# Kernel tuning notes

Measured on AMD Instinct MI355X. Metric: run time of the kernel, lower is better.

The kernel has to match this reference:

```python
"""Hybrid bidirectional encoder trunk: DEPTH layers of parallel head groups (grouped-query attention with qk-RMSNorm and 2-D axial rotary | differential attention with partial rotary), dense SwiGLU FFN, adaLN shift/scale/gate conditioning, and a final conditioned RMSNorm.
The same parameter arrays are applied to two request groups.
Inputs: x_prompt (BATCH, SEQ, D_MODEL), x_sample (DEC_BATCH, DEC_SEQ, D_MODEL), c_prompt (BATCH, D_MODEL), c_sample (DEC_BATCH, D_MODEL); per-layer weights stacked on a leading DEPTH axis.
Outputs: (y_prompt (BATCH, SEQ, D_MODEL), y_sample (DEC_BATCH, DEC_SEQ, D_MODEL)).
"""
import math
import jax, jax.numpy as jnp
from jax import lax

D_MODEL = 1024
BATCH = 2
SEQ = 16384
DEPTH = 2
DEC_BATCH = 1
DEC_SEQ = 16384

HEAD_DIM = 64
A_HEADS = 8
A_KV_HEADS = 2
A_GROUP = A_HEADS // A_KV_HEADS
B_HEADS = 4
B_V_DIM = 2 * HEAD_DIM
A_WIDTH = A_HEADS * HEAD_DIM
B_WIDTH = B_HEADS * B_V_DIM
MIX_WIDTH = A_WIDTH + B_WIDTH
A_Q = A_HEADS * HEAD_DIM
A_KV = A_KV_HEADS * HEAD_DIM
B_QK = B_HEADS * 2 * HEAD_DIM
B_V = B_HEADS * B_V_DIM
IN_WIDTH = A_Q + 2 * A_KV + 2 * B_QK + B_V
SPLIT_POINTS = (A_Q, A_Q + A_KV, A_Q + 2 * A_KV, A_Q + 2 * A_KV + B_QK, A_Q + 2 * A_KV + 2 * B_QK)
D_FF = -(-8 * D_MODEL // (3 * 256)) * 256
GRID_W = 64
AXIAL_THETA = 10000.0
ROPE_THETA = 500000.0
PARTIAL_ROT = HEAD_DIM // 4
Q_BLOCK = 128
NORM_EPS = 1e-6


def rms_norm(x, g):
    xf = x.astype(jnp.float32)
    y = xf * lax.rsqrt(jnp.mean(xf * xf, axis=-1, keepdims=True) + NORM_EPS)
    return (y * g.astype(jnp.float32)).astype(x.dtype)


def rope_tables(pos, dim, theta):
    inv = 1.0 / (theta ** (jnp.arange(0, dim, 2, dtype=jnp.float32) / dim))
    ang = pos.astype(jnp.float32)[:, None] * inv[None, :]
    return (jnp.cos(ang), jnp.sin(ang))


def rotate(x, cos, sin):
    half = x.shape[-1] // 2
    xf = x.astype(jnp.float32)
    x1, x2 = xf[..., :half], xf[..., half:]
    c = cos[:, None, :]
    s = sin[:, None, :]
    return jnp.concatenate([x1 * c - x2 * s, x1 * s + x2 * c], axis=-1).astype(x.dtype)


def axial_rope(x, tabs):
    cos_r, sin_r, cos_c, sin_c = tabs
    half = HEAD_DIM // 2
    return jnp.concatenate([rotate(x[..., :half], cos_r, sin_r), rotate(x[..., half:], cos_c, sin_c)], axis=-1)


def partial_rope(x, cos, sin):
    return jnp.concatenate([rotate(x[..., :PARTIAL_ROT], cos, sin), x[..., PARTIAL_ROT:]], axis=-1)


def sweep_query_blocks(fn, qs):
    b, s = qs[0].shape[:2]
    nb = s // Q_BLOCK
    blocks = tuple(jnp.moveaxis(q.reshape((b, nb, Q_BLOCK) + q.shape[2:]), 1, 0) for q in qs)
    out = lax.map(fn, blocks)
    out = jnp.moveaxis(out, 0, 1)
    return out.reshape((b, s) + out.shape[3:])


def gqa_attention(q, k, v):
    scale = HEAD_DIM ** -0.5

    def block(qs):
        (qb,) = qs
        sc = jnp.einsum("bqkgd,bskd->bkgqs", qb, k).astype(jnp.float32) * scale
        p = jax.nn.softmax(sc, axis=-1).astype(v.dtype)
        return jnp.einsum("bkgqs,bskd->bqkgd", p, v)

    return sweep_query_blocks(block, (q,))


def diff_attention(q1, q2, k1, k2, v, lam):
    scale = HEAD_DIM ** -0.5

    def block(qs):
        q1b, q2b = qs
        s1 = jnp.einsum("bqhd,bshd->bhqs", q1b, k1).astype(jnp.float32) * scale
        s2 = jnp.einsum("bqhd,bshd->bhqs", q2b, k2).astype(jnp.float32) * scale
        p = (jax.nn.softmax(s1, axis=-1) - lam * jax.nn.softmax(s2, axis=-1)).astype(v.dtype)
        return jnp.einsum("bhqs,bshe->bqhe", p, v)

    return sweep_query_blocks(block, (q1, q2))


def encoder_layer(x, c_act, tabs_axial, tabs_partial, layer_idx, w_ada, b_ada, g_mix, w_in, g_q_a, g_k_a,
                  lam_q1, lam_k1, lam_q2, lam_k2, g_subln, w_out, g_ffn, w_gate_up, w_down):
    b, s, _ = x.shape
    mod = (c_act @ w_ada + b_ada)[:, None, :]
    sh1, sc1, gt1, sh2, sc2, gt2 = jnp.split(mod, 6, axis=-1)

    h = rms_norm(x, g_mix) * (1.0 + sc1) + sh1
    proj = h @ w_in
    qa, ka, va, qb, kb, vb = jnp.split(proj, SPLIT_POINTS, axis=-1)

    qa = axial_rope(rms_norm(qa.reshape(b, s, A_HEADS, HEAD_DIM), g_q_a), tabs_axial)
    qa = qa.reshape(b, s, A_KV_HEADS, A_GROUP, HEAD_DIM)
    ka = axial_rope(rms_norm(ka.reshape(b, s, A_KV_HEADS, HEAD_DIM), g_k_a), tabs_axial)
    va = va.reshape(b, s, A_KV_HEADS, HEAD_DIM)
    o_a = gqa_attention(qa, ka, va).reshape(b, s, A_WIDTH)

    cos_p, sin_p = tabs_partial
    qb = partial_rope(qb.reshape(b, s, B_HEADS * 2, HEAD_DIM), cos_p, sin_p).reshape(b, s, B_HEADS, 2, HEAD_DIM)
    kb = partial_rope(kb.reshape(b, s, B_HEADS * 2, HEAD_DIM), cos_p, sin_p).reshape(b, s, B_HEADS, 2, HEAD_DIM)
    vb = vb.reshape(b, s, B_HEADS, B_V_DIM)
    lam_init = 0.8 - 0.6 * math.exp(-0.3 * layer_idx)
    lam = (jnp.exp(jnp.sum(lam_q1.astype(jnp.float32) * lam_k1.astype(jnp.float32)))
           - jnp.exp(jnp.sum(lam_q2.astype(jnp.float32) * lam_k2.astype(jnp.float32))) + lam_init)
    o_b = diff_attention(qb[..., 0, :], qb[..., 1, :], kb[..., 0, :], kb[..., 1, :], vb, lam)
    o_b = (rms_norm(o_b, g_subln) * (1.0 - lam_init)).reshape(b, s, B_WIDTH)

    mixed = jnp.concatenate([o_a, o_b], axis=-1) @ w_out
    x = x + gt1 * mixed

    h = rms_norm(x, g_ffn) * (1.0 + sc2) + sh2
    gate, up = jnp.split(h @ w_gate_up, 2, axis=-1)
    x = x + gt2 * ((jax.nn.silu(gate) * up) @ w_down)
    return x


def run_trunk(x, c, w_ada, b_ada, g_mix, w_in, g_q_a, g_k_a, lam_q1, lam_k1, lam_q2, lam_k2, g_subln,
              w_out, g_ffn, w_gate_up, w_down, w_ada_final, b_ada_final, g_final):
    n = x.shape[1]
    rows = n // GRID_W
    row_idx = jnp.repeat(jnp.arange(rows), GRID_W)
    col_idx = jnp.tile(jnp.arange(GRID_W), rows)
    tabs_axial = rope_tables(row_idx, HEAD_DIM // 2, AXIAL_THETA) + rope_tables(col_idx, HEAD_DIM // 2, AXIAL_THETA)
    tabs_partial = rope_tables(jnp.arange(n), PARTIAL_ROT, ROPE_THETA)
    c_act = jax.nn.silu(c)
    for l in range(DEPTH):
        x = encoder_layer(x, c_act, tabs_axial, tabs_partial, l, w_ada[l], b_ada[l], g_mix[l], w_in[l],
                          g_q_a[l], g_k_a[l], lam_q1[l], lam_k1[l], lam_q2[l], lam_k2[l], g_subln[l],
                          w_out[l], g_ffn[l], w_gate_up[l], w_down[l])
    mod = (c_act @ w_ada_final + b_ada_final)[:, None, :]
    shift, scale = jnp.split(mod, 2, axis=-1)
    return rms_norm(x, g_final) * (1.0 + scale) + shift


def setup_inputs(seed: int = 0) -> dict:
    key = jax.random.key(seed)
    ks = jax.random.split(key, 24)
    f32 = jnp.float32
    nrm = lambda k, shape, s: jax.random.normal(k, shape, f32) * s
    return {
        "x_prompt": nrm(ks[0], (BATCH, SEQ, D_MODEL), 1.0),
        "x_sample": nrm(ks[1], (DEC_BATCH, DEC_SEQ, D_MODEL), 1.0),
        "c_prompt": nrm(ks[2], (BATCH, D_MODEL), 1.0),
        "c_sample": nrm(ks[3], (DEC_BATCH, D_MODEL), 1.0),
        "w_ada": nrm(ks[4], (DEPTH, D_MODEL, 6 * D_MODEL), 0.5 * D_MODEL ** -0.5),
        "b_ada": nrm(ks[5], (DEPTH, 6 * D_MODEL), 0.02),
        "g_mix": 1.0 + nrm(ks[6], (DEPTH, D_MODEL), 0.05),
        "w_in": nrm(ks[7], (DEPTH, D_MODEL, IN_WIDTH), D_MODEL ** -0.5),
        "g_q_a": 1.0 + nrm(ks[8], (DEPTH, HEAD_DIM), 0.05),
        "g_k_a": 1.0 + nrm(ks[9], (DEPTH, HEAD_DIM), 0.05),
        "lam_q1": nrm(ks[10], (DEPTH, HEAD_DIM), 0.1),
        "lam_k1": nrm(ks[11], (DEPTH, HEAD_DIM), 0.1),
        "lam_q2": nrm(ks[12], (DEPTH, HEAD_DIM), 0.1),
        "lam_k2": nrm(ks[13], (DEPTH, HEAD_DIM), 0.1),
        "g_subln": 1.0 + nrm(ks[14], (DEPTH, B_V_DIM), 0.05),
        "w_out": nrm(ks[15], (DEPTH, MIX_WIDTH, D_MODEL), MIX_WIDTH ** -0.5),
        "g_ffn": 1.0 + nrm(ks[16], (DEPTH, D_MODEL), 0.05),
        "w_gate_up": nrm(ks[17], (DEPTH, D_MODEL, 2 * D_FF), D_MODEL ** -0.5),
        "w_down": nrm(ks[18], (DEPTH, D_FF, D_MODEL), D_FF ** -0.5),
        "w_ada_final": nrm(ks[19], (D_MODEL, 2 * D_MODEL), 0.5 * D_MODEL ** -0.5),
        "b_ada_final": nrm(ks[20], (2 * D_MODEL,), 0.02),
        "g_final": 1.0 + nrm(ks[21], (D_MODEL,), 0.05),
    }


def reference(x_prompt, x_sample, c_prompt, c_sample, w_ada, b_ada, g_mix, w_in, g_q_a, g_k_a,
              lam_q1, lam_k1, lam_q2, lam_k2, g_subln, w_out, g_ffn, w_gate_up, w_down,
              w_ada_final, b_ada_final, g_final):
    y_prompt = run_trunk(x_prompt, c_prompt, w_ada, b_ada, g_mix, w_in, g_q_a, g_k_a, lam_q1, lam_k1,
                         lam_q2, lam_k2, g_subln, w_out, g_ffn, w_gate_up, w_down,
                         w_ada_final, b_ada_final, g_final)
    y_sample = run_trunk(x_sample, c_sample, w_ada, b_ada, g_mix, w_in, g_q_a, g_k_a, lam_q1, lam_k1,
                         lam_q2, lam_k2, g_subln, w_out, g_ffn, w_gate_up, w_down,
                         w_ada_final, b_ada_final, g_final)
    return (y_prompt, y_sample)
```

## Files before the change

### kernel.hip

```cpp
#include <hip/hip_runtime.h>
#include <hip/hip_cooperative_groups.h>
#include <cstdio>
#include <cstdint>
#include <cmath>
namespace cg = cooperative_groups;
namespace pg8 {
#define PG8_LAS __attribute__((address_space(3)))
typedef unsigned short bf16_t;
typedef short bf16x8 __attribute__((ext_vector_type(8)));
typedef float f32x4 __attribute__((ext_vector_type(4)));
typedef unsigned u32x4 __attribute__((ext_vector_type(4)));
constexpr int BM = 256, BK = 64, HALF = 128, HTB = HALF * BK * 2  , STAGE_BYTES = 8 * HTB, NXCD = 8, WGM = 8;

__host__ __device__ __forceinline__ int lds_byte(int r, int c) { const int st = (r >> 4) * 2 + (c >> 5), rr = r & 15, cc = c & 31, ob = rr * 64 + cc * 2; return st * 1024 + (ob ^ (((ob >> 9) & 1) << 5)); }
__host__ __device__ __forceinline__ void stage_rc(int b, int& R, int& C) { const int st = b / 1024, sb = b % 1024, swz = sb ^ (((sb >> 9) & 1) << 5); R = (st >> 1) * 16 + swz / 64; C = (st & 1) * 32 + (swz % 64) / 2; }
__host__ __device__ __forceinline__ int perm32(int rho) { const int n = rho >> 4, i = rho & 15; return 8 * (i >> 2) + 4 * n + (i & 3); }

struct Unit { int pm, pn; };
struct Gemm { const bf16_t* A; const bf16_t* Bt; int M, N, K; };

struct StaticOrder {
    int nM, nN, nwg, G, c;
    __host__ __device__ void init(int M, int N, int G_, int c_) { nM = M / BM; nN = N / BM; nwg = nM * nN; G = G_; c = c_; }
    __host__ __device__ bool next(int i, Unit& u) const {
// ... 506 lines not shown
}
__device__ __forceinline__ void kload2(bf16x8*kf,lds_cptr kp,int j){ kf[2*j]=*(const __attribute__((address_space(3))) bf16x8*)(kp+j*2048); kf[2*j+1]=*(const __attribute__((address_space(3))) bf16x8*)(kp+j*2048+512); }
__device__ __forceinline__ s16x4 vtr(lds_cptr p){ return __builtin_bit_cast(s16x4,__builtin_amdgcn_ds_read_tr16_b64_v4i16((__attribute__((address_space(3))) v4i16_t*)p)); }
__device__ __forceinline__ float rowmax(const f32x16&p0,const f32x16&p1){
  float a=max3f(p0[0],p0[1],p1[0]),b=max3f(p0[2],p0[3],p1[1]);a=max3f(a,p1[2],p1[3]);
  #pragma unroll
  for(int r=4;r<16;r+=4){a=max3f(a,p0[r],p0[r+1]);b=max3f(b,p0[r+2],p0[r+3]);a=max3f(a,p1[r],p1[r+1]);b=max3f(b,p1[r+2],p1[r+3]);}
  const float m=max2f(a,b);
  auto rr=__builtin_amdgcn_permlane32_swap(__float_as_uint(m),__float_as_uint(m),false,false);
  return max2f(__uint_as_float(rr[0]),__uint_as_float(rr[1]));
}
__device__ __forceinline__ void pv(f32x16*o,int vb,bf16x8 pa0,bf16x8 pa1,bf16x8 pa2,bf16x8 pa3){
  #pragma unroll
  for(int d0=0;d0<4;++d0){s16x4 lo[4],hi[4];
    #pragma unroll
    for(int ks=0;ks<4;++ks){
      asm volatile("ds_read_b64_tr_b16 %0,%1 offset:%c2":"=&v"(lo[ks]):"v"(vb),"i"(d0*4096+ks*1024):"memory");
      asm volatile("ds_read_b64_tr_b16 %0,%1 offset:%c2":"=&v"(hi[ks]):"v"(vb),"i"(d0*4096+ks*1024+512):"memory");}
    asm volatile("s_waitcnt lgkmcnt(0)":::"memory");SBAR();
    #define PK(k) (bf16x8){lo[k][0],lo[k][1],lo[k][2],lo[k][3],hi[k][0],hi[k][1],hi[k][2],hi[k][3]}
    o[d0]=__builtin_amdgcn_mfma_f32_32x32x16_bf16(pa0,PK(0),o[d0],0,0,0);
    o[d0]=__builtin_amdgcn_mfma_f32_32x32x16_bf16(pa1,PK(1),o[d0],0,0,0);
    o[d0]=__builtin_amdgcn_mfma_f32_32x32x16_bf16(pa2,PK(2),o[d0],0,0,0);
    o[d0]=__builtin_amdgcn_mfma_f32_32x32x16_bf16(pa3,PK(3),o[d0],0,0,0);
    #undef PK
  }
}

#ifndef ATTN_STORE16
#define ATTN_STORE16(p,v) (*(u32x4*)(p)=(v))
#endif
template<int THRL,bool FIXED> __device__ __forceinline__ void attn_unit(int qb,const bf16*Qp,const bf16*__restrict__ Kh,const bf16*__restrict__ Vh,bf16*Op,int PO,char*shm){
  int tid_=threadIdx.x; asm volatile("":"+v"(tid_)); const int tid=tid_,lane=tid&63,r32=lane&31,hi=lane>>5; const int wid=__builtin_amdgcn_readfirstlane(tid>>6);
  const int q0=qb*QB;
  const bf16*Qw=Qp+(long)(q0+wid*QBLK)*PQ;
  const unsigned lds0=(unsigned)(uintptr_t)shm;
  float*wsf=(float*)(shm+LDS_WS)+wid*64;
  const bf16*ksrc=Kh+(long)lane*PQ+wid*8;
  const bf16*vsrc=Vh+(long)(16*(wid&3)+(lane>>2))*PQ+(wid>>2)*32+(lane&3)*8;
  const unsigned kdst=lds0+LDS_K+wid*1024, vdst=lds0+LDS_V+wid*1024;
  #define DMA_K(t,slot) glds16(ksrc+(long)(t)*KVBLK*PQ,(unsigned)__builtin_amdgcn_readfirstlane(kdst+(slot)))
  #define VSL(t) ((((t))&3)*VSLOTB)
  #define DMA_V(t,slot) do{ glds16(vsrc+(long)(t)*KVBLK*PQ,(unsigned)__builtin_amdgcn_readfirstlane(vdst+(slot))); glds16(vsrc+(long)(t)*KVBLK*PQ+64,(unsigned)__builtin_amdgcn_readfirstlane(vdst+(slot)+8192)); }while(0)
  const int vb0=(int)(lds0+LDS_V)+((lane>>4)&1)*32+(lane&3)*8+(4*hi+((lane&15)>>2))*64;
  const char*Kbase=shm+LDS_K; bf16x8 kf[8];
  const lds_cptr shm3=(lds_cptr)shm; const lds_cptr kp0=shm3+LDS_K+hi*1024+r32*16; const lds_cptr vp0=shm3+LDS_V+((lane>>4)&1)*32+(lane&3)*8+(4*hi+((lane&15)>>2))*64;
  constexpr int NT=SEQ/KVBLK;
  DMA_K(0,0);DMA_V(0,VSL(0));DMA_K(1,SLOTB);DMA_V(1,VSL(1));
  bf16x8 qr[4];
  #pragma unroll
  for(int d0=0;d0<4;++d0)qr[d0]=*reinterpret_cast<const bf16x8*>(&Qw[(long)r32*PQ+d0*16+hi*8]);
  float mhat=0.f,l_reg=0.f;f32x16 o[4];o[0]=f32x16{};o[1]=f32x16{};o[2]=f32x16{};o[3]=f32x16{};f32x16 negm=f32x16{};asm volatile("":"+v"(negm));
  #define CMASK(P0,P1,t) do{}while(0)
  bool resc=false;
  #define START(P0,P1) do{ const float rm=rowmax(P0,P1); resc=false; \
    { const float dl=rm; mhat=fadd_s(mhat,dl); \
      _Pragma("unroll") for(int r=0;r<16;++r){P0[r]=fsub_s(P0[r],dl);P1[r]=fsub_s(P1[r],dl);} \
      _Pragma("unroll") for(int r=0;r<16;++r)negm[r]=-mhat; asm volatile("":"+v"(negm)); } \
    _Pragma("unroll") for(int r=0;r<16;++r)P0[r]=__builtin_amdgcn_exp2f(P0[r]); }while(0)
  #define RESC() do{ if(resc){ asm volatile("s_waitcnt lgkmcnt(0)":::"memory"); \
      _Pragma("unroll") for(int d_=0;d_<4;++d_) _Pragma("unroll") for(int r=0;r<16;++r)o[d_][r]*=wsf[crow(r,hi)]; } }while(0)
  f32x16 pA0,pA1,pB0,pB1;
  int sl_prev=0,sl_cur=0,sl_next=SLOTB;
  #define ROT() do{sl_prev=sl_cur;sl_cur=sl_next;sl_next=(sl_next==(NSLOT-1)*SLOTB)?0:sl_next+SLOTB;}while(0)
  DMA_K(2,2*SLOTB);
  WAIT_BAR(3);
  qkt(pA0,pA1,Kbase,qr,negm,r32,hi);asm volatile("s_nop 15\n\ts_nop 7":"+v"(pA0),"+v"(pA1));CMASK(pA0,pA1,0);
  START(pA0,pA1);
  _Pragma("unroll") for(int r=0;r<16;++r)pA1[r]=__builtin_amdgcn_exp2f(pA1[r]);
  WAIT_BAR(0);
  DMA_K(3,0);DMA_V(2,VSL(2));
  ROT();
  kload8(kf,kp0+sl_cur);
  WAIT_BAR(3);
  s16x4 vlo[8],vhi[8]; u32x4 pw0,pw1,pw2,pw3;
  #define PKW(P,B) cvtpk_s(P[B],P[B+1])
  #define PAF(k) __builtin_bit_cast(bf16x8,pw##k)
  #define VFR(i) (bf16x8){vlo[i][0],vlo[i][1],vlo[i][2],vlo[i][3],vhi[i][0],vhi[i][1],vhi[i][2],vhi[i][3]}
  #define PIN(x) asm volatile("":"+v"(x))
  #define MX3(a,b,c) __builtin_fmaxf(__builtin_fmaxf((a),(b)),(c))
  #define GAPA(MF,A0,A1,A2,A3,W0,W1,PW) do{ MF; sacc+=A0; sacc+=A1; sacc+=A2; sacc+=A3; PIN(sacc); W0; W1; PIN(PW); SBAR(); }while(0)
  #define EX(v) __builtin_amdgcn_exp2f(v)
  #define GAPB(MF,X,B) do{ MF; X[B]=EX(X[B]); X[B+1]=EX(X[B+1]); PIN(X); SBAR(); }while(0)
  #define VRD2(i) do{ vlo[i]=vtr(vp_+(8192+((i)>>2)*4096+((i)&3)*1024)); vhi[i]=vtr(vp_+(8192+((i)>>2)*4096+((i)&3)*1024+512)); SBAR(); }while(0)
  #define VRD(i) do{ vlo[i]=vtr(vp_+(((i)>>2)*4096+((i)&3)*1024)); vhi[i]=vtr(vp_+(((i)>>2)*4096+((i)&3)*1024+512)); }while(0)
  #define KRD(G,j) do{ if(G){ kload2(kf,kp0+sl_next,j); SBAR(); } }while(0)
  #define STEP(C0,C1,P0,P1,t,GK,GV,GL) do{ SBAR(); \
    const lds_cptr vp_=vp0+VSL((t)-1); \
    VRD(0); SBAR(); float sacc=(P0[0]+P0[1]); \
    GAPA(C0=__builtin_amdgcn_mfma_f32_32x32x16_bf16(kf[0],qr[0],negm,0,0,0), P0[2],P0[3],P0[4],P0[5],     pw0[0]=PKW(P0,0), pw0[1]=PKW(P0,2), pw0); \
    VRD(4); SBAR(); GAPA(C1=__builtin_amdgcn_mfma_f32_32x32x16_bf16(kf[1],qr[0],negm,0,0,0), P0[6],P0[7],P0[8],P0[9],     pw0[2]=PKW(P0,4), pw0[3]=PKW(P0,6), pw0); \
    VRD(1); SBAR(); GAPA(C0=__builtin_amdgcn_mfma_f32_32x32x16_bf16(kf[2],qr[1],C0,0,0,0),   P0[10],P0[11],P0[12],P0[13], pw1[0]=PKW(P0,8), pw1[1]=PKW(P0,10), pw1); \
    VRD(5); SBAR(); GAPA(C1=__builtin_amdgcn_mfma_f32_32x32x16_bf16(kf[3],qr[1],C1,0,0,0),   P0[14],P0[15],P1[0],P1[1],   pw1[2]=PKW(P0,12),pw1[3]=PKW(P0,14), pw1); \
    VRD(2); SBAR(); GAPA(C0=__builtin_amdgcn_mfma_f32_32x32x16_bf16(kf[4],qr[2],C0,0,0,0),   P1[2],P1[3],P1[4],P1[5],     pw2[0]=PKW(P1,0), pw2[1]=PKW(P1,2), pw2); \
    VRD(6); SBAR(); GAPA(C1=__builtin_amdgcn_mfma_f32_32x32x16_bf16(kf[5],qr[2],C1,0,0,0),   P1[6],P1[7],P1[8],P1[9],     pw2[2]=PKW(P1,4), pw2[3]=PKW(P1,6), pw2); \
    VRD(3); SBAR(); GAPA(C0=__builtin_amdgcn_mfma_f32_32x32x16_bf16(kf[6],qr[3],C0,0,0,0),   P1[10],P1[11],P1[12],P1[13], pw3[0]=PKW(P1,8), pw3[1]=PKW(P1,10), pw3); \
    VRD(7); SBAR(); GAPA(C1=__builtin_amdgcn_mfma_f32_32x32x16_bf16(kf[7],qr[3],C1,0,0,0),   P1[14],P1[15],0.f,0.f,       pw3[2]=PKW(P1,12),pw3[3]=PKW(P1,14), pw3); \
    l_reg+=sacc; \
    if(GK){DMA_K((t)+3,sl_cur);} if(GV){DMA_V((t)+2,VSL((t)+2));} \
    CMASK(C0,C1,t); \
    if constexpr(!FIXED){ float a=MX3(C0[0],C0[1],C1[0]),b=MX3(C0[2],C0[3],C1[1]); a=MX3(a,C1[2],C1[3]); \
      _Pragma("unroll") for(int r=4;r<16;r+=4){a=MX3(a,C0[r],C0[r+1]);b=MX3(b,C0[r+2],C0[r+3]);a=MX3(a,C1[r],C1[r+1]);b=MX3(b,C1[r+2],C1[r+3]);} \
      float rm=__builtin_fmaxf(a,b); { auto rr=__builtin_amdgcn_permlane32_swap(__float_as_uint(rm),__float_as_uint(rm),false,false); rm=__builtin_fmaxf(__uint_as_float(rr[0]),__uint_as_float(rr[1])); } \
      resc=false; \
      if(__builtin_expect(__any(rm>(float)THRL),0)){ const float dl=__builtin_fmaxf(rm,0.f); mhat+=dl; \
        _Pragma("unroll") for(int r=0;r<16;++r){C0[r]-=dl;C1[r]-=dl;} \
        _Pragma("unroll") for(int r=0;r<16;++r)negm[r]=-mhat; asm volatile("":"+v"(negm)); \
        const float f=__builtin_amdgcn_exp2f(-dl); l_reg*=f; if(hi==0)wsf[r32]=f; resc=true; } } \
    SBAR(); \
    GAPB(o[0]=__builtin_amdgcn_mfma_f32_32x32x16_bf16(PAF(0),VFR(0),o[0],0,0,0), C0,0); VRD2(0); \
    GAPB(o[1]=__builtin_amdgcn_mfma_f32_32x32x16_bf16(PAF(0),VFR(4),o[1],0,0,0), C0,2); VRD2(4); \
    GAPB(o[0]=__builtin_amdgcn_mfma_f32_32x32x16_bf16(PAF(1),VFR(1),o[0],0,0,0), C0,4); VRD2(1); \
    GAPB(o[1]=__builtin_amdgcn_mfma_f32_32x32x16_bf16(PAF(1),VFR(5),o[1],0,0,0), C0,6); VRD2(5); \
    GAPB(o[0]=__builtin_amdgcn_mfma_f32_32x32x16_bf16(PAF(2),VFR(2),o[0],0,0,0), C0,8); VRD2(2); \
    GAPB(o[1]=__builtin_amdgcn_mfma_f32_32x32x16_bf16(PAF(2),VFR(6),o[1],0,0,0), C0,10); VRD2(6); \
    GAPB(o[0]=__builtin_amdgcn_mfma_f32_32x32x16_bf16(PAF(3),VFR(3),o[0],0,0,0), C0,12); VRD2(3); \
    GAPB(o[1]=__builtin_amdgcn_mfma_f32_32x32x16_bf16(PAF(3),VFR(7),o[1],0,0,0), C0,14); VRD2(7); \
    GAPB(o[2]=__builtin_amdgcn_mfma_f32_32x32x16_bf16(PAF(0),VFR(0),o[2],0,0,0), C1,0); \
    GAPB(o[3]=__builtin_amdgcn_mfma_f32_32x32x16_bf16(PAF(0),VFR(4),o[3],0,0,0), C1,2); \
    KRD(GL,0); GAPB(o[2]=__builtin_amdgcn_mfma_f32_32x32x16_bf16(PAF(1),VFR(1),o[2],0,0,0), C1,4); \
    KRD(GL,1); GAPB(o[3]=__builtin_amdgcn_mfma_f32_32x32x16_bf16(PAF(1),VFR(5),o[3],0,0,0), C1,6); \
    KRD(GL,2); GAPB(o[2]=__builtin_amdgcn_mfma_f32_32x32x16_bf16(PAF(2),VFR(2),o[2],0,0,0), C1,8); \
    KRD(GL,3); GAPB(o[3]=__builtin_amdgcn_mfma_f32_32x32x16_bf16(PAF(2),VFR(6),o[3],0,0,0), C1,10); \
    GAPB(o[2]=__builtin_amdgcn_mfma_f32_32x32x16_bf16(PAF(3),VFR(3),o[2],0,0,0), C1,12); \
    GAPB(o[3]=__builtin_amdgcn_mfma_f32_32x32x16_bf16(PAF(3),VFR(7),o[3],0,0,0), C1,14); \
    }while(0)
  int t=1;
  #undef CMASK
  #define CMASK(P0,P1,t) do{}while(0)
  for(;t+5<NT;t+=2){
    STEP(pB0,pB1,pA0,pA1,t,true,true,true);     WAIT_BAR(5); RESC(); ROT();
    STEP(pA0,pA1,pB0,pB1,t+1,true,true,true);   WAIT_BAR(5); RESC(); ROT();
  }
  #undef CMASK
  #define CMASK(P0,P1,t) do{}while(0)
  #define ENDW(tt) do{ if((tt)+3<NT){WAIT_BAR(5);} else if((tt)+2<NT){WAIT_BAR(4);} else {WAIT_BAR(0);} }while(0)
  for(;t+1<NT;t+=2){
    STEP(pB0,pB1,pA0,pA1,t,(t+3<NT),(t+2<NT),(t+1<NT));       ENDW(t);   RESC(); ROT();
    STEP(pA0,pA1,pB0,pB1,t+1,(t+4<NT),(t+3<NT),(t+2<NT));     ENDW(t+1); RESC(); ROT();
  }
  STEP(pB0,pB1,pA0,pA1,NT-1,false,false,false); RESC();
  { float sacc=pB0[0]+pB0[1]; _Pragma("unroll") for(int r=2;r<16;++r)sacc+=pB0[r]; _Pragma("unroll") for(int r=0;r<16;++r)sacc+=pB1[r]; l_reg+=sacc;
    pw0=(u32x4){PKW(pB0,0),PKW(pB0,2),PKW(pB0,4),PKW(pB0,6)};pw1=(u32x4){PKW(pB0,8),PKW(pB0,10),PKW(pB0,12),PKW(pB0,14)};pw2=(u32x4){PKW(pB1,0),PKW(pB1,2),PKW(pB1,4),PKW(pB1,6)};pw3=(u32x4){PKW(pB1,8),PKW(pB1,10),PKW(pB1,12),PKW(pB1,14)};
    SBAR(); pv(o,vb0+VSL(NT-1),PAF(0),PAF(1),PAF(2),PAF(3)); }
  asm volatile("s_waitcnt lgkmcnt(0)\n\ts_barrier":::"memory");
  #undef PKW
  #undef PAF
  #undef VFR
  #undef PIN
  #undef MX3
  #undef GAPA
  #undef GAPB
  #undef EX
  #undef VRD
  #undef VRD2
  #undef KRD
  #undef STEP
  #undef ENDW
  {auto rr=__builtin_amdgcn_permlane32_swap(__float_as_uint(l_reg),__float_as_uint(l_reg),false,false);l_reg=__uint_as_float(rr[0])+__uint_as_float(rr[1]);}
  if(hi==0)wsf[32+r32]=l_reg;asm volatile("s_waitcnt lgkmcnt(0)":::"memory");
  float rli[16];
  #pragma unroll
  for(int r=0;r<16;++r)rli[r]=__builtin_amdgcn_rcpf(wsf[32+crow(r,hi)]);
  bf16*Ow=Op+(long)(q0+wid*QBLK)*PO;
  { bf16*stg=(bf16*)(shm+LDS_OST)+wid*4096;
    #pragma unroll
    for(int r=0;r<16;++r){const int orow=crow(r,hi);
      #pragma unroll
      for(int d0=0;d0<4;++d0)stg[orow*128+d0*32+r32]=__float2bfloat16(o[d0][r]*rli[r]);}
    asm volatile("s_waitcnt lgkmcnt(0)":::"memory");
    #pragma unroll
// ... 124 lines not shown
            if (r < I_GU) { const int nblk = GU / 32, kb = r / nblk, nb = r % nblk; const int n0 = 32 * nb; const int half = n0 >= DFF ? 1 : 0, j = n0 - half * DFF;
                p0_transpose_item(a.in[17] + (size_t)l * DM * GU, DM, GU, wl + W_IN_E + W_OUT_E, 64 * kb, n0, 256 * (j >> 7) + 128 * half + (j & 127), scr, F.lane); continue; } r -= I_GU;
            { const int nblk = DM / 32, kb = r / nblk, nb = r % nblk; p0_transpose_item(a.in[18] + (size_t)l * DFF * DM, DFF, DM, wl + W_IN_E + W_OUT_E + W_GU_E, 64 * kb, 32 * nb, 32 * nb, scr, F.lane); }
        }
    }
}

constexpr int RB = 4;
__device__ __forceinline__ void e_norm_mod(const Frame& F, const float* x0, const float* x1, const float* g, const float* modl, int off_sh, int off_sc, bf16* XN) {
    for (int m0 = F.gw; m0 < MROWS; m0 += F.NGW * RB) {
        f32x4 v[RB][4];
#pragma unroll
        for (int r = 0; r < RB; ++r) { const int m = m0 + r * F.NGW; if (m < MROWS) { const f32x4* xr = (const f32x4*)xrow(x0, x1, m) + F.lane;
#pragma unroll
            for (int j = 0; j < 4; ++j) v[r][j] = xr[64 * j]; } }
#pragma unroll
        for (int r = 0; r < RB; ++r) { const int m = m0 + r * F.NGW; if (m < MROWS) { const int b = m >> 14; float s2 = 0.f;
#pragma unroll
            for (int j = 0; j < 4; ++j) s2 += (v[r][j].x * v[r][j].x + v[r][j].y * v[r][j].y) + (v[r][j].z * v[r][j].z + v[r][j].w * v[r][j].w);
            const float rstd = __builtin_amdgcn_rsqf(wave_sum(s2, F.lane) * (1.f / DM) + NORM_EPS);
            const f32x4* gp = (const f32x4*)g + F.lane; const f32x4* scp = (const f32x4*)(modl + b * ADA + off_sc) + F.lane; const f32x4* shp = (const f32x4*)(modl + b * ADA + off_sh) + F.lane;
            unsigned long long* o8 = (unsigned long long*)(XN + (size_t)m * DM) + F.lane;
#pragma unroll
            for (int j = 0; j < 4; ++j) { const f32x4 o = v[r][j] * rstd * gp[64 * j] * (1.0f + scp[64 * j]) + shp[64 * j];
                o8[64 * j] = (unsigned long long)pk2(o.x, o.y) | ((unsigned long long)pk2(o.z, o.w) << 32); } } }
    }
}
__device__ __forceinline__ void e_scale_ss(const Frame& F, const float* x0, const float* x1, const float* g, const float* modl, int off_sc, bf16* XN, float* ss) {
    for (int m0 = F.gw; m0 < MROWS; m0 += F.NGW * RB) {
        f32x4 v[RB][4];
#pragma unroll
        for (int r = 0; r < RB; ++r) { const int m = m0 + r * F.NGW; if (m < MROWS) { const f32x4* xr = (const f32x4*)xrow(x0, x1, m) + F.lane;
#pragma unroll
            for (int j = 0; j < 4; ++j) v[r][j] = xr[64 * j]; } }
#pragma unroll
        for (int r = 0; r < RB; ++r) { const int m = m0 + r * F.NGW; if (m < MROWS) { const int b = m >> 14; float s2 = 0.f;
#pragma unroll
            for (int j = 0; j < 4; ++j) s2 += (v[r][j].x * v[r][j].x + v[r][j].y * v[r][j].y) + (v[r][j].z * v[r][j].z + v[r][j].w * v[r][j].w);
            s2 = wave_sum(s2, F.lane); if (F.lane == 0) ss[m] = s2;
            const f32x4* gp = (const f32x4*)g + F.lane; const f32x4* scp = (const f32x4*)(modl + b * ADA + off_sc) + F.lane;
            unsigned long long* o8 = (unsigned long long*)(XN + (size_t)m * DM) + F.lane;
#pragma unroll
            for (int j = 0; j < 4; ++j) { const f32x4 o = v[r][j] * gp[64 * j] * (1.0f + scp[64 * j]);
                o8[64 * j] = (unsigned long long)pk2(o.x, o.y) | ((unsigned long long)pk2(o.z, o.w) << 32); } } }
    }
}
__device__ __forceinline__ void e_shift_gemv(const Frame& F, unsigned char* ws) {
    const float* MOD = (const float*)(ws + WS_MOD);
    for (int T = F.gw; T < DEPTH * (INW + GU); T += F.NGW) {
        const int l = T / (INW + GU); int r = T % (INW + GU);
        const bf16* wl = (const bf16*)(ws + WS_W) + (size_t)l * W_LAYER_E; const bf16* wrow; const float* sh; float* dst; int dstride;
        if (r < INW) { wrow = wl + (size_t)r * DM; sh = MOD + (size_t)l * 3 * ADA; dst = (float*)(ws + WS_SHW1) + (size_t)l * 3 * INW + r; dstride = INW; }
        else { r -= INW; wrow = wl + W_IN_E + W_OUT_E + (size_t)r * DM; sh = MOD + (size_t)l * 3 * ADA + 3 * DM; dst = (float*)(ws + WS_SHW2) + (size_t)l * 3 * GU + r; dstride = GU; }
        const v4u w0 = *((const v4u*)wrow + 2 * F.lane), w1 = *((const v4u*)wrow + 2 * F.lane + 1);
        float wf[16];
#pragma unroll
        for (int i = 0; i < 4; ++i) { wf[2 * i] = __builtin_bit_cast(float, w0[i] << 16); wf[2 * i + 1] = __builtin_bit_cast(float, w0[i] & 0xffff0000u);
            wf[8 + 2 * i] = __builtin_bit_cast(float, w1[i] << 16); wf[8 + 2 * i + 1] = __builtin_bit_cast(float, w1[i] & 0xffff0000u); }
#pragma unroll
        for (int b = 0; b < 3; ++b) { const f32x4* sp = (const f32x4*)(sh + (size_t)b * ADA) + 4 * F.lane; float a = 0.f;
#pragma unroll
            for (int i = 0; i < 4; ++i) { const f32x4 sv = sp[i]; a += (sv.x * wf[4 * i] + sv.y * wf[4 * i + 1]) + (sv.z * wf[4 * i + 2] + sv.w * wf[4 * i + 3]); }
            a = wave_sum(a, F.lane); if (F.lane == 0) dst[(size_t)b * dstride] = a; }
    }
}
__device__ __forceinline__ void e_final(const Frame& F, float* out, const float* g, const float* modf) {
    for (int m0 = F.gw; m0 < MROWS; m0 += F.NGW * RB) {
        f32x4 v[RB][4];
#pragma unroll
        for (int r = 0; r < RB; ++r) { const int m = m0 + r * F.NGW; if (m < MROWS) { const f32x4* xr = (const f32x4*)(out + (size_t)m * DM) + F.lane;
#pragma unroll
            for (int j = 0; j < 4; ++j) v[r][j] = xr[64 * j]; } }
#pragma unroll
        for (int r = 0; r < RB; ++r) { const int m = m0 + r * F.NGW; if (m < MROWS) { const int b = m >> 14; float s2 = 0.f;
#pragma unroll
            for (int j = 0; j < 4; ++j) s2 += (v[r][j].x * v[r][j].x + v[r][j].y * v[r][j].y) + (v[r][j].z * v[r][j].z + v[r][j].w * v[r][j].w);
            const float rstd = __builtin_amdgcn_rsqf(wave_sum(s2, F.lane) * (1.f / DM) + NORM_EPS);
            f32x4* xr = (f32x4*)(out + (size_t)m * DM) + F.lane;
            const f32x4* gp = (const f32x4*)g + F.lane; const f32x4* shp = (const f32x4*)(modf + b * 2 * DM) + F.lane; const f32x4* scp = (const f32x4*)(modf + b * 2 * DM + DM) + F.lane;
#pragma unroll
            for (int j = 0; j < 4; ++j) xr[64 * j] = v[r][j] * rstd * gp[64 * j] * (1.0f + scp[64 * j]) + shp[64 * j]; } }
    }
}
__device__ __forceinline__ float sq8(v4u w) { float s = 0.f;
#pragma unroll
    for (int i = 0; i < 4; ++i) { const float lo = __builtin_bit_cast(float, w[i] << 16), hi = __builtin_bit_cast(float, w[i] & 0xffff0000u); s += lo * lo + hi * hi; }
    return s; }
__device__ __forceinline__ void e_qk_fix(const Frame& F, bf16* PROJ, const float* gq, const float* gk, const f32x2* TP, const f32x2* TR, const f32x2* TC, float C2, unsigned* guard) {
    float mq2 = 0.f, mk2 = 0.f;
    const int d = F.lane, i = d & 15;
    const float g_q = gq[d], g_k = gk[d];
    for (int m = F.gw; m < MROWS; m += F.NGW) {
        bf16* pr = PROJ + (size_t)m * INW; const int t = m & (SEQL - 1);
        const f32x2 cs = (d < 32) ? TR[(t >> 6) * 16 + i] : TC[(t & 63) * 16 + i];
        float v[10];
#pragma unroll
        for (int hh = 0; hh < 10; ++hh) v[hh] = bf2f(pr[hh * 64 + d]);
        { float sq = sq8(*((const v4u*)(pr + 768) + d)), sk = sq8(*((const v4u*)(pr + 1280) + d));
          sq += shx(sq, d, 1); sk += shx(sk, d, 1); sq += shx(sq, d, 2); sk += shx(sk, d, 2); sq += shx(sq, d, 4); sk += shx(sk, d, 4);
          mq2 = fmaxf(mq2, sq); mk2 = fmaxf(mk2, sk); }
        float w[4]; int col[4];
#pragma unroll
        for (int it = 0; it < 4; ++it) { const int sub = it * 4 + (d >> 4); col[it] = (sub < 8 ? 768 + sub * 64 : 1280 + (sub - 8) * 64) + i; w[it] = bf2f(pr[col[it]]); }
        const f32x2 cp = TP[t * 8 + (d & 7)];
#pragma unroll
        for (int hh = 0; hh < 10; ++hh) {
            const float ss = wave_sum(v[hh] * v[hh], d);
            const float y = v[hh] * __builtin_amdgcn_rsqf(ss * (1.f / 64.f) + NORM_EPS) * (hh < 8 ? g_q : g_k);
            const float p = shx(y, d, 16);
            float o = (d & 16) ? (p * cs.y + y * cs.x) : (y * cs.x - p * cs.y);
            if (hh < 8) o *= C2;
            pr[hh * 64 + d] = (bf16)f2bf(o);
        }
#pragma unroll
        for (int it = 0; it < 4; ++it) {
            const float y = w[it], p = shx(y, d, 8);
            const float o = (d & 8) ? (p * cp.y + y * cp.x) : (y * cp.x - p * cp.y);
            pr[col[it]] = (bf16)f2bf(o);
        }
    }
#pragma unroll
    for (int o = 1; o < 64; o <<= 1) { mq2 = fmaxf(mq2, shx(mq2, d, o)); mk2 = fmaxf(mk2, shx(mk2, d, o)); }
    LAS float* red = (LAS float*)(F.lds);
    __syncthreads();
    if (F.lane == 0) { red[F.wave * 2] = mq2; red[F.wave * 2 + 1] = mk2; }
    __syncthreads();
    if (F.tid < 2) { float m = 0.f;
#pragma unroll
        for (int w = 0; w < 8; ++w) m = fmaxf(m, red[w * 2 + F.tid]);
        atomicMax(guard + F.tid, __builtin_bit_cast(unsigned, m)); }
    __syncthreads();
}
__device__ __forceinline__ void e_diff_combine(const Frame& F, bf16* MIX, const bf16* O2, const float* lq1, const float* lk1, const float* lq2, const float* lk2, const float* gsub, float lam_init) {
    const float lam = __expf(wave_sum(lq1[F.lane] * lk1[F.lane], F.lane)) - __expf(wave_sum(lq2[F.lane] * lk2[F.lane], F.lane)) + lam_init;
    const float g0 = gsub[2 * F.lane] * (1.0f - lam_init), g1 = gsub[2 * F.lane + 1] * (1.0f - lam_init);
    for (int m0 = F.gw; m0 < MROWS; m0 += F.NGW * RB) {
        unsigned a[RB][4], b[RB][4];
#pragma unroll
        for (int r = 0; r < RB; ++r) { const int m = m0 + r * F.NGW; if (m < MROWS) { const unsigned* p1 = (const unsigned*)(MIX + (size_t)m * DM + 512) + F.lane; const unsigned* p2 = (const unsigned*)(O2 + (size_t)m * 512) + F.lane;
#pragma unroll
            for (int h = 0; h < 4; ++h) { a[r][h] = p1[64 * h]; b[r][h] = p2[64 * h]; } } }
#pragma unroll
        for (int r = 0; r < RB; ++r) { const int m = m0 + r * F.NGW; if (m < MROWS) { unsigned* p1 = (unsigned*)(MIX + (size_t)m * DM + 512) + F.lane;
#pragma unroll
            for (int h = 0; h < 4; ++h) {
                const float d0 = bf2f((unsigned short)(a[r][h] & 0xffffu)) - lam * bf2f((unsigned short)(b[r][h] & 0xffffu));
                const float d1 = bf2f((unsigned short)(a[r][h] >> 16)) - lam * bf2f((unsigned short)(b[r][h] >> 16));
                const float rn = __builtin_amdgcn_rsqf(wave_sum(d0 * d0 + d1 * d1, F.lane) * (1.f / 128.f) + NORM_EPS);
                p1[64 * h] = pk2(d0 * rn * g0, d1 * rn * g1);
            } } }
    }
}
#define RLX_AGENT __ATOMIC_RELAXED, __HIP_MEMORY_SCOPE_AGENT
#define XB_TMO      128
#define XB_XCNT(j)  (256  + 64 * (j))
#define XB_XSUB(j)  (1280 + 64 * (j))
#define XB_XGEN(j)  (2304 + 64 * (j))
#define XB_TOP      3328
#define XB_TOPGEN   3392
#define XCD_BAR_WORDS 3456
#define XB_SPIN_CAP (1u << 18)

__device__ __forceinline__ unsigned xb_ld(unsigned* p)              { return __hip_atomic_load(p, __ATOMIC_RELAXED, __HIP_MEMORY_SCOPE_AGENT); }
__device__ __forceinline__ unsigned xb_add(unsigned* p, unsigned v) { return __hip_atomic_fetch_add(p, v, __ATOMIC_RELAXED, __HIP_MEMORY_SCOPE_AGENT); }
__device__ __forceinline__ unsigned xb_xcc_id() { return (unsigned)__builtin_amdgcn_s_getreg((3 << 11) | 20) & 0xFu; }
#define XB_SPIN(cond, bar) do { unsigned _sp = 0; while (cond) { __builtin_amdgcn_s_sleep(1); \
    if ((++_sp & 255u) == 0u) { if (xb_ld(&(bar)[XB_TMO])) break; if (_sp > XB_SPIN_CAP) { atomicAdd(&(bar)[XB_TMO], 1u); break; } } } } while (0)

struct XcdBarrier {
    unsigned* bar; unsigned x;
    volatile LAS unsigned* st;
};

__device__ __forceinline__ XcdBarrier xcd_barrier_post(unsigned* bar, volatile LAS unsigned* st) {
    XcdBarrier b; b.bar = bar; b.x = (unsigned)__builtin_amdgcn_readfirstlane((int)xb_xcc_id()); b.st = st;
    if (threadIdx.x == 0) (void)xb_add(&bar[XB_XCNT(b.x)], 1u);
    return b;
}
__device__ __forceinline__ void xcd_barrier_complete(unsigned* bar, unsigned x, unsigned& nloc, unsigned& nx) {
    const unsigned G = gridDim.x * gridDim.y * gridDim.z;
    unsigned sum, cnt, mine, sp = 0u;
    for (;;) {
        sum = 0u; cnt = 0u; mine = 0u;
#pragma unroll
        for (unsigned j = 0; j < 16; ++j) { const unsigned c = xb_ld(&bar[XB_XCNT(j)]); sum += c; cnt += (c > 0u) ? 1u : 0u; mine = (j == x) ? c : mine; }
        if (sum == G) break;
        __builtin_amdgcn_s_sleep(1);
        if ((++sp & 255u) == 0u) { if (xb_ld(&bar[XB_TMO])) break; if (sp > XB_SPIN_CAP) { atomicAdd(&bar[XB_TMO], 1u); break; } }
    }
    nloc = mine > 0u ? mine : 1u; nx = cnt > 0u ? cnt : 1u;
}

__device__ __forceinline__ void xcd_barrier(const XcdBarrier& b) {
    asm volatile("s_waitcnt vmcnt(0)" ::: "memory");
    __syncthreads();
    if (threadIdx.x == 0) {
        unsigned* bar = b.bar;
        unsigned bx = b.x; asm volatile("" : "+s"(bx));
        __builtin_amdgcn_s_waitcnt(0);
        unsigned nloc = b.st[0], nx = b.st[1];
        if (nloc == 0u) { xcd_barrier_complete(bar, bx, nloc, nx); b.st[0] = nloc; b.st[1] = nx; }
        const unsigned old = xb_add(&bar[XB_XSUB(bx)], 1u);
        const unsigned gen = old / nloc;
        if (old + 1u == (gen + 1u) * nloc) {
            __builtin_amdgcn_fence(__ATOMIC_RELEASE, "agent");
            asm volatile("s_waitcnt vmcnt(0)" ::: "memory");
            const unsigned og = xb_add(&bar[XB_TOP], 1u);
            const unsigned tg = og / nx;
            if (og + 1u == (tg + 1u) * nx) xb_add(&bar[XB_TOPGEN], 1u);
            else XB_SPIN(xb_ld(&bar[XB_TOPGEN]) == tg, bar);
            __builtin_amdgcn_fence(__ATOMIC_ACQUIRE, "agent");
            xb_add(&bar[XB_XGEN(bx)], 1u);
            asm volatile("s_waitcnt vmcnt(0)" ::: "memory");
// ... 120 lines not shown
```

Measured before the change: 10.75 ms.

## Vectorize qk-norm/rotary fixup with 16-byte loads and next-row prefetch

Rewrites the per-row q/k RMSNorm plus rotary fixup so each lane handles 8 contiguous bf16 elements through 128-bit loads and stores instead of scalar bf16 accesses. Reductions drop from full-wave sums to 8-lane shuffles, and the next row's data is software-prefetched into registers while the current row is processed. A small attention-loop tweak also computes the second V LDS pointer once and pins it in a register rather than adding an immediate offset per read. The fixup pass should issue far fewer memory transactions, at the cost of more registers and a more complex lane-to-element mapping.

```diff
diff --git a/kernel.hip b/kernel.hip
--- a/kernel.hip
+++ b/kernel.hip
@@ -612,11 +612,11 @@
   #define GAPA(MF,A0,A1,A2,A3,W0,W1,PW) do{ MF; sacc+=A0; sacc+=A1; sacc+=A2; sacc+=A3; PIN(sacc); W0; W1; PIN(PW); SBAR(); }while(0)
   #define EX(v) __builtin_amdgcn_exp2f(v)
   #define GAPB(MF,X,B) do{ MF; X[B]=EX(X[B]); X[B+1]=EX(X[B+1]); PIN(X); SBAR(); }while(0)
-  #define VRD2(i) do{ vlo[i]=vtr(vp_+(8192+((i)>>2)*4096+((i)&3)*1024)); vhi[i]=vtr(vp_+(8192+((i)>>2)*4096+((i)&3)*1024+512)); SBAR(); }while(0)
+  #define VRD2(i) do{ vlo[i]=vtr(vq_+(((i)>>2)*4096+((i)&3)*1024)); vhi[i]=vtr(vq_+(((i)>>2)*4096+((i)&3)*1024+512)); SBAR(); }while(0)
   #define VRD(i) do{ vlo[i]=vtr(vp_+(((i)>>2)*4096+((i)&3)*1024)); vhi[i]=vtr(vp_+(((i)>>2)*4096+((i)&3)*1024+512)); }while(0)
   #define KRD(G,j) do{ if(G){ kload2(kf,kp0+sl_next,j); SBAR(); } }while(0)
   #define STEP(C0,C1,P0,P1,t,GK,GV,GL) do{ SBAR(); \
-    const lds_cptr vp_=vp0+VSL((t)-1); \
+    const lds_cptr vp_=vp0+VSL((t)-1); lds_cptr vq_=vp_+8192; asm volatile("":"+v"(vq_));   \
     VRD(0); SBAR(); float sacc=(P0[0]+P0[1]); \
     GAPA(C0=__builtin_amdgcn_mfma_f32_32x32x16_bf16(kf[0],qr[0],negm,0,0,0), P0[2],P0[3],P0[4],P0[5],     pw0[0]=PKW(P0,0), pw0[1]=PKW(P0,2), pw0); \
     VRD(4); SBAR(); GAPA(C1=__builtin_amdgcn_mfma_f32_32x32x16_bf16(kf[1],qr[0],negm,0,0,0), P0[6],P0[7],P0[8],P0[9],     pw0[2]=PKW(P0,4), pw0[3]=PKW(P0,6), pw0); \
@@ -907,42 +907,67 @@
             for (int j = 0; j < 4; ++j) xr[64 * j] = v[r][j] * rstd * gp[64 * j] * (1.0f + scp[64 * j]) + shp[64 * j]; } }
     }
 }
-__device__ __forceinline__ float sq8(v4u w) { float s = 0.f;
-#pragma unroll
-    for (int i = 0; i < 4; ++i) { const float lo = __builtin_bit_cast(float, w[i] << 16), hi = __builtin_bit_cast(float, w[i] & 0xffff0000u); s += lo * lo + hi * hi; }
-    return s; }
+__device__ __forceinline__ void unpk8(v4u w, float* f) {
+#pragma unroll
+    for (int i = 0; i < 4; ++i) { f[2 * i] = __builtin_bit_cast(float, w[i] << 16); f[2 * i + 1] = __builtin_bit_cast(float, w[i] & 0xffff0000u); } }
+__device__ __forceinline__ v4u pk8(const float* f) { v4u w; w.x = pk2(f[0], f[1]); w.y = pk2(f[2], f[3]); w.z = pk2(f[4], f[5]); w.w = pk2(f[6], f[7]); return w; }
 __device__ __forceinline__ void e_qk_fix(const Frame& F, bf16* PROJ, const float* gq, const float* gk, const f32x2* TP, const f32x2* TR, const f32x2* TC, float C2, unsigned* guard) {
     float mq2 = 0.f, mk2 = 0.f;
-    const int d = F.lane, i = d & 15;
-    const float g_q = gq[d], g_k = gk[d];
-    for (int m = F.gw; m < MROWS; m += F.NGW) {
+    const int d = F.lane, l7 = d & 7;
+    float g_q[8], g_k[8];
+#pragma unroll
+    for (int j = 0; j < 8; ++j) { g_q[j] = gq[8 * l7 + j]; g_k[j] = gk[8 * l7 + j]; }
+    const bool second = (d & 2) != 0;
+    const bool bsec = (d & 1) != 0;
+    const bool brot = l7 < 2;
+    int m = F.gw;
+    v4u qa = {0, 0, 0, 0}, ka = {0, 0, 0, 0}, qb = {0, 0, 0, 0}, kb = {0, 0, 0, 0};
+    if (m < MROWS) { const bf16* pr = PROJ + (size_t)m * INW; qa = *((const v4u*)pr + d); if (d < 16) ka = *((const v4u*)(pr + 512) + d); qb = *((const v4u*)(pr + 768) + d); kb = *((const v4u*)(pr + 1280) + d); }
+    while (m < MROWS) {
+        const int mn = m + F.NGW;
+        v4u nqa = {0, 0, 0, 0}, nka = {0, 0, 0, 0}, nqb = {0, 0, 0, 0}, nkb = {0, 0, 0, 0};
+        if (mn < MROWS) { const bf16* pn = PROJ + (size_t)mn * INW; nqa = *((const v4u*)pn + d); if (d < 16) nka = *((const v4u*)(pn + 512) + d); nqb = *((const v4u*)(pn + 768) + d); nkb = *((const v4u*)(pn + 1280) + d); }
         bf16* pr = PROJ + (size_t)m * INW; const int t = m & (SEQL - 1);
-        const f32x2 cs = (d < 32) ? TR[(t >> 6) * 16 + i] : TC[(t & 63) * 16 + i];
-        float v[10];
-#pragma unroll
-        for (int hh = 0; hh < 10; ++hh) v[hh] = bf2f(pr[hh * 64 + d]);
-        { float sq = sq8(*((const v4u*)(pr + 768) + d)), sk = sq8(*((const v4u*)(pr + 1280) + d));
+        f32x2 ca[8], cp[8];
+        { const f32x2* tb = (l7 < 4) ? TR + (t >> 6) * 16 + 8 * (d & 1) : TC + (t & 63) * 16 + 8 * (d & 1);
+#pragma unroll
+          for (int j = 0; j < 8; ++j) ca[j] = tb[j];
+#pragma unroll
+          for (int j = 0; j < 8; ++j) cp[j] = TP[t * 8 + j]; }
+        float q[8], k[8], y[8];
+        unpk8(qa, q); unpk8(ka, k);
+        { float ss = 0.f;
+#pragma unroll
+          for (int j = 0; j < 8; ++j) ss += q[j] * q[j];
+          ss += shx(ss, d, 1); ss += shx(ss, d, 2); ss += shx(ss, d, 4);
+          const float rn = __builtin_amdgcn_rsqf(ss * (1.f / 64.f) + NORM_EPS);
+#pragma unroll
+          for (int j = 0; j < 8; ++j) y[j] = q[j] * rn * g_q[j];
+#pragma unroll
+          for (int j = 0; j < 8; ++j) { const float p = shx(y[j], d, 2); q[j] = (second ? (p * ca[j].y + y[j] * ca[j].x) : (y[j] * ca[j].x - p * ca[j].y)) * C2; }
+          *((v4u*)pr + d) = pk8(q); }
+        { float ss = 0.f;
+#pragma unroll
+          for (int j = 0; j < 8; ++j) ss += k[j] * k[j];
+          ss += shx(ss, d, 1); ss += shx(ss, d, 2); ss += shx(ss, d, 4);
+          const float rn = __builtin_amdgcn_rsqf(ss * (1.f / 64.f) + NORM_EPS);
+#pragma unroll
+          for (int j = 0; j < 8; ++j) y[j] = k[j] * rn * g_k[j];
+#pragma unroll
+          for (int j = 0; j < 8; ++j) { const float p = shx(y[j], d, 2); k[j] = second ? (p * ca[j].y + y[j] * ca[j].x) : (y[j] * ca[j].x - p * ca[j].y); }
+          if (d < 16) *((v4u*)(pr + 512) + d) = pk8(k); }
+        { unpk8(qb, q); unpk8(kb, k);
+          float sq = 0.f, sk = 0.f;
+#pragma unroll
+          for (int j = 0; j < 8; ++j) { sq += q[j] * q[j]; sk += k[j] * k[j]; }
           sq += shx(sq, d, 1); sk += shx(sk, d, 1); sq += shx(sq, d, 2); sk += shx(sk, d, 2); sq += shx(sq, d, 4); sk += shx(sk, d, 4);
-          mq2 = fmaxf(mq2, sq); mk2 = fmaxf(mk2, sk); }
-        float w[4]; int col[4];
-#pragma unroll
-        for (int it = 0; it < 4; ++it) { const int sub = it * 4 + (d >> 4); col[it] = (sub < 8 ? 768 + sub * 64 : 1280 + (sub - 8) * 64) + i; w[it] = bf2f(pr[col[it]]); }
-        const f32x2 cp = TP[t * 8 + (d & 7)];
-#pragma unroll
-        for (int hh = 0; hh < 10; ++hh) {
-            const float ss = wave_sum(v[hh] * v[hh], d);
-            const float y = v[hh] * __builtin_amdgcn_rsqf(ss * (1.f / 64.f) + NORM_EPS) * (hh < 8 ? g_q : g_k);
-            const float p = shx(y, d, 16);
-            float o = (d & 16) ? (p * cs.y + y * cs.x) : (y * cs.x - p * cs.y);
-            if (hh < 8) o *= C2;
-            pr[hh * 64 + d] = (bf16)f2bf(o);
-        }
-#pragma unroll
-        for (int it = 0; it < 4; ++it) {
-            const float y = w[it], p = shx(y, d, 8);
-            const float o = (d & 8) ? (p * cp.y + y * cp.x) : (y * cp.x - p * cp.y);
-            pr[col[it]] = (bf16)f2bf(o);
-        }
+          mq2 = fmaxf(mq2, sq); mk2 = fmaxf(mk2, sk);
+#pragma unroll
+          for (int j = 0; j < 8; ++j) { const float pq = shx(q[j], d, 1), pk = shx(k[j], d, 1);
+              y[j] = bsec ? (pq * cp[j].y + q[j] * cp[j].x) : (q[j] * cp[j].x - pq * cp[j].y);
+              k[j] = bsec ? (pk * cp[j].y + k[j] * cp[j].x) : (k[j] * cp[j].x - pk * cp[j].y); }
+          if (brot) { *((v4u*)(pr + 768) + d) = pk8(y); *((v4u*)(pr + 1280) + d) = pk8(k); } }
+        m = mn; qa = nqa; ka = nka; qb = nqb; kb = nkb;
     }
 #pragma unroll
     for (int o = 1; o < 64; o <<= 1) { mq2 = fmaxf(mq2, shx(mq2, d, o)); mk2 = fmaxf(mk2, shx(mk2, d, o)); }
@@ -950,10 +975,10 @@
     __syncthreads();
     if (F.lane == 0) { red[F.wave * 2] = mq2; red[F.wave * 2 + 1] = mk2; }
     __syncthreads();
-    if (F.tid < 2) { float m = 0.f;
-#pragma unroll
-        for (int w = 0; w < 8; ++w) m = fmaxf(m, red[w * 2 + F.tid]);
-        atomicMax(guard + F.tid, __builtin_bit_cast(unsigned, m)); }
+    if (F.tid < 2) { float mm = 0.f;
+#pragma unroll
+        for (int w = 0; w < 8; ++w) mm = fmaxf(mm, red[w * 2 + F.tid]);
+        atomicMax(guard + F.tid, __builtin_bit_cast(unsigned, mm)); }
     __syncthreads();
 }
 __device__ __forceinline__ void e_diff_combine(const Frame& F, bf16* MIX, const bf16* O2, const float* lq1, const float* lk1, const float* lq2, const float* lk2, const float* gsub, float lam_init) {
```

After: 10.58 ms. About the same (-1.6%).
